# Kernel tuning notes

Hardware: AMD Instinct MI355X
Metric: run time of the kernel (lower is better)

Reference implementation:

```python
"""Hybrid decoder trunk: one Hymba-style layer of parallel head groups plus a convolutional gated MLP.

Each layer computes:
  h   = RMSNorm(x)
  [q_a,k_a,v_a,f_a, q_b,k_b,v_b] = h @ W_in          (one combined input projection)
  A   = forgetting attention (FoX) over 16 heads, data-dependent cumulative decay bias, causal,
        swept over 128-query blocks
  B   = LongNet-style dilated sliding-window attention over 16 heads: every head evaluates the three
        (window, dilation) patterns (128,1), (512,4), (2048,16) on stride-gathered keys (backwards only),
        with a shared T5 relative-position bias, and the three branch outputs are merged with weights
        proportional to their softmax denominators
  x   = x + concat(RMSNorm_a(A), RMSNorm_b(B)) @ W_out
  x   = x + W_down( silu(causal_dwconv3(x_n W_gate)) * (x_n W_val) ),  x_n = RMSNorm(x)
Final RMSNorm on the output.

Inputs:  x (BATCH, SEQ, D_MODEL) float32; per-layer weights stacked on a leading DEPTH axis;
         rel_bias_table (N_BUCKETS, N_HEADS_DIL) shared by all layers.
Output:  (BATCH, SEQ, D_MODEL).
"""
import math
import jax, jax.numpy as jnp
from jax import lax
import numpy as np

D_MODEL = 4096
BATCH = 1
SEQ = 8192
DEPTH = 1

HEAD_DIM = 128
N_HEADS_FOX = 16
N_HEADS_DIL = 16
FOX_WIDTH = N_HEADS_FOX * HEAD_DIM
DIL_WIDTH = N_HEADS_DIL * HEAD_DIM
MIX_WIDTH = FOX_WIDTH + DIL_WIDTH
IN_PROJ_WIDTH = 3 * FOX_WIDTH + N_HEADS_FOX + 3 * DIL_WIDTH
DILATED_PATTERNS = ((128, 1), (512, 4), (2048, 16))
N_BUCKETS = 32
MAX_DISTANCE = 2048
D_FF = 11008
CONV_WIDTH = 3
Q_BLOCK = 128
RMS_EPS = 1e-6


def _branch_offsets():
    offs = [np.arange(w // d + 1, dtype=np.int32) * d for (w, d) in DILATED_PATTERNS]
    lens = tuple(int(o.shape[0]) for o in offs)
    return np.concatenate(offs), lens


DIL_OFFSETS, DIL_BRANCH_LENS = _branch_offsets()


def rms_norm(x, g):
    xf = x.astype(jnp.float32)
    y = xf * lax.rsqrt(jnp.mean(xf * xf, axis=-1, keepdims=True) + RMS_EPS)
    return (y * g.astype(jnp.float32)).astype(x.dtype)


def t5_causal_bucket(dist):
    """T5 unidirectional relative-position bucket for non-negative distances."""
    max_exact = N_BUCKETS // 2
    d_f = jnp.maximum(dist, 1).astype(jnp.float32)
    large = max_exact + (jnp.log(d_f / max_exact) / math.log(MAX_DISTANCE / max_exact)
                         * (N_BUCKETS - max_exact)).astype(jnp.int32)
    large = jnp.minimum(large, N_BUCKETS - 1)
    return jnp.where(dist < max_exact, dist, large)


def to_heads(t, n_heads):
    b, s, _ = t.shape
    return t.reshape(b, s, n_heads, HEAD_DIM).transpose(0, 2, 1, 3)


def to_blocks(t):
    b, h, s = t.shape[:3]
    t = t.reshape((b, h, s // Q_BLOCK, Q_BLOCK) + t.shape[3:])
    return jnp.moveaxis(t, 2, 0)


def from_blocks(t):
    nb, b, h, q, hd = t.shape
    t = jnp.moveaxis(t, 0, 2).reshape(b, h, nb * q, hd)
    return t.transpose(0, 2, 1, 3).reshape(b, nb * q, h * hd)


def forgetting_attention(q, k, v, log_f):
    """q,k,v (B,H,S,hd); log_f (B,H,S) float32 log forget gates.
    logit[t,s] = q_t.k_s/sqrt(hd) + sum_{s<j<=t} log f_j, causal."""
    s_len = q.shape[2]
    scale = HEAD_DIM ** -0.5
    c = jnp.cumsum(log_f, axis=-1)
    key_pos = jnp.arange(s_len, dtype=jnp.int32)
    starts = jnp.arange(s_len // Q_BLOCK, dtype=jnp.int32) * Q_BLOCK

    def block(args):
        qb, cb, t0 = args
        logits = jnp.einsum('bhqd,bhkd->bhqk', qb, k).astype(jnp.float32) * scale
        logits = logits + cb[..., None] - c[:, :, None, :]
        q_pos = t0 + jnp.arange(Q_BLOCK, dtype=jnp.int32)
        mask = key_pos[None, :] <= q_pos[:, None]
        logits = jnp.where(mask, logits, -jnp.inf)
        p = jax.nn.softmax(logits, axis=-1)
        return jnp.einsum('bhqk,bhkd->bhqd', p.astype(v.dtype), v)

    out = lax.map(block, (to_blocks(q), to_blocks(c), starts))
    return from_blocks(out)


def dilated_attention(q, k, v, rel_bias_table):
    """q,k,v (B,H,S,hd). For each query t and each pattern (w,d) the keys are t, t-d, ..., t-w
    (gathered by stride); branch outputs are combined with weights s_i / sum_j s_j where s_i is
    the softmax denominator of branch i."""
    s_len = q.shape[2]
    scale = HEAD_DIM ** -0.5
    offsets = jnp.asarray(DIL_OFFSETS)
    bias = rel_bias_table[t5_causal_bucket(offsets)].astype(jnp.float32).T
    starts = jnp.arange(s_len // Q_BLOCK, dtype=jnp.int32) * Q_BLOCK

    def block(args):
        qb, t0 = args
        q_pos = t0 + jnp.arange(Q_BLOCK, dtype=jnp.int32)
        k_pos = q_pos[:, None] - offsets[None, :]
        valid = k_pos >= 0
        k_idx = jnp.maximum(k_pos, 0)
        kg = k[:, :, k_idx]
        vg = v[:, :, k_idx]
        logits = jnp.einsum('bhqd,bhqjd->bhqj', qb, kg).astype(jnp.float32) * scale
        logits = logits + bias[None, :, None, :]
        logits = jnp.where(valid, logits, -jnp.inf)
        outs, lses = [], []
        start = 0
        for n in DIL_BRANCH_LENS:
            l = logits[..., start:start + n]
            m = jnp.max(l, axis=-1, keepdims=True)
            p = jnp.exp(l - m)
            den = jnp.sum(p, axis=-1, keepdims=True)
            o = jnp.einsum('bhqj,bhqjd->bhqd', (p / den).astype(vg.dtype), vg[..., start:start + n, :])
            outs.append(o.astype(jnp.float32))
            lses.append(m + jnp.log(den))
            start += n
        w = jax.nn.softmax(jnp.concatenate(lses, axis=-1), axis=-1)
        o = sum(w[..., i:i + 1] * outs[i] for i in range(len(outs)))
        return o.astype(qb.dtype)

    out = lax.map(block, (to_blocks(q), starts))
    return from_blocks(out)


def causal_dwconv(h, w, b):
    """Depthwise causal conv over positions. h (B,S,F), w (CONV_WIDTH,F), b (F,)."""
    s_len = h.shape[1]
    hp = jnp.pad(h, ((0, 0), (CONV_WIDTH - 1, 0), (0, 0)))
    out = sum(hp[:, i:i + s_len, :] * w[i] for i in range(CONV_WIDTH))
    return out + b


def setup_inputs(seed: int = 0) -> dict:
    key = jax.random.key(seed)
    ks = jax.random.split(key, 16)
    f32 = jnp.float32
    nrm = lambda k, shape, s: jax.random.normal(k, shape, f32) * s
    return {
        "x": nrm(ks[0], (BATCH, SEQ, D_MODEL), 1.0),
        "attn_norm_g": 1.0 + nrm(ks[1], (DEPTH, D_MODEL), 0.02),
        "w_in": nrm(ks[2], (DEPTH, D_MODEL, IN_PROJ_WIDTH), D_MODEL ** -0.5),
        "fox_forget_b": 2.0 + nrm(ks[3], (DEPTH, N_HEADS_FOX), 0.1),
        "rel_bias_table": nrm(ks[4], (N_BUCKETS, N_HEADS_DIL), 0.1),
        "fox_out_norm_g": 1.0 + nrm(ks[5], (DEPTH, FOX_WIDTH), 0.02),
        "dil_out_norm_g": 1.0 + nrm(ks[6], (DEPTH, DIL_WIDTH), 0.02),
        "w_out": nrm(ks[7], (DEPTH, MIX_WIDTH, D_MODEL), MIX_WIDTH ** -0.5),
        "ffn_norm_g": 1.0 + nrm(ks[8], (DEPTH, D_MODEL), 0.02),
        "w_up": nrm(ks[9], (DEPTH, D_MODEL, 2 * D_FF), D_MODEL ** -0.5),
        "conv_w": nrm(ks[10], (DEPTH, CONV_WIDTH, D_FF), CONV_WIDTH ** -0.5),
        "conv_b": nrm(ks[11], (DEPTH, D_FF), 0.02),
        "w_down": nrm(ks[12], (DEPTH, D_FF, D_MODEL), D_FF ** -0.5),
        "final_norm_g": 1.0 + nrm(ks[13], (D_MODEL,), 0.02),
    }


def reference(x, attn_norm_g, w_in, fox_forget_b, rel_bias_table, fox_out_norm_g, dil_out_norm_g,
              w_out, ffn_norm_g, w_up, conv_w, conv_b, w_down, final_norm_g):
    c0 = 3 * FOX_WIDTH
    c1 = c0 + N_HEADS_FOX
    for l in range(DEPTH):
        h = rms_norm(x, attn_norm_g[l])
        proj = jnp.einsum('bsd,de->bse', h, w_in[l])
        q_a, k_a, v_a = (to_heads(t, N_HEADS_FOX) for t in jnp.split(proj[..., :c0], 3, axis=-1))
        f_logit = proj[..., c0:c1].astype(jnp.float32) + fox_forget_b[l].astype(jnp.float32)
        log_f = jax.nn.log_sigmoid(f_logit).transpose(0, 2, 1)
        q_b, k_b, v_b = (to_heads(t, N_HEADS_DIL) for t in jnp.split(proj[..., c1:], 3, axis=-1))

        out_a = forgetting_attention(q_a, k_a, v_a, log_f)
        out_b = dilated_attention(q_b, k_b, v_b, rel_bias_table)
        mixed = jnp.concatenate([rms_norm(out_a, fox_out_norm_g[l]),
                                 rms_norm(out_b, dil_out_norm_g[l])], axis=-1)
        x = x + jnp.einsum('bse,ed->bsd', mixed, w_out[l])

        hn = rms_norm(x, ffn_norm_g[l])
        up = jnp.einsum('bsd,df->bsf', hn, w_up[l])
        gate, val = up[..., :D_FF], up[..., D_FF:]
        gate = causal_dwconv(gate, conv_w[l], conv_b[l])
        x = x + jnp.einsum('bsf,fd->bsd', jax.nn.silu(gate) * val, w_down[l])
    return rms_norm(x, final_norm_g)
```

## Files before the change

kernel.hip:

```cpp
#include <hip/hip_runtime.h>
#include <hip/hip_bf16.h>
#include <hip/hip_cooperative_groups.h>
#include <cstdio>
#include <cstdint>
namespace cg = cooperative_groups;
namespace pg8 {
#define PG8_LAS __attribute__((address_space(3)))
typedef unsigned short bf16_t;
typedef short bf16x8 __attribute__((ext_vector_type(8)));
typedef float f32x4 __attribute__((ext_vector_type(4)));
typedef unsigned u32x4 __attribute__((ext_vector_type(4)));
constexpr int BM = 256, BK = 64, HALF = 128, HTB = HALF * BK * 2  , STAGE_BYTES = 8 * HTB, NXCD = 8, WGM = 8;

__host__ __device__ __forceinline__ int lds_byte(int r, int c) { const int st = (r >> 4) * 2 + (c >> 5), rr = r & 15, cc = c & 31, ob = rr * 64 + cc * 2; return st * 1024 + (ob ^ (((ob >> 9) & 1) << 5)); }
__host__ __device__ __forceinline__ void stage_rc(int b, int& R, int& C) { const int st = b / 1024, sb = b % 1024, swz = sb ^ (((sb >> 9) & 1) << 5); R = (st >> 1) * 16 + swz / 64; C = (st & 1) * 32 + (swz % 64) / 2; }
__host__ __device__ __forceinline__ int perm32(int rho) { const int n = rho >> 4, i = rho & 15; return 8 * (i >> 2) + 4 * n + (i & 3); }

struct Unit { int pm, pn; };
struct Gemm { const bf16_t* A; const bf16_t* Bt; int M, N, K; };

struct StaticOrder {
    int nM, nN, nwg, G, c, wgm;
    __host__ __device__ void init(int M, int N, int G_, int c_, int wgm_ = WGM) { nM = M / BM; nN = N / BM; nwg = nM * nN; G = G_; c = c_; wgm = wgm_; }
    __host__ __device__ bool next(int i, Unit& u) const {
// ... 24 lines not shown
                    *(u32x4*)(hb + (size_t)(row0 + ai * HALF + m * 16) * 128) = w; } }
        if (u.pn < 16) {
#pragma unroll
            for (int bj = 0; bj < 2; ++bj) { float mx = 0.f;
#pragma unroll
                for (int ai = 0; ai < 2; ++ai)
#pragma unroll
                    for (int m = 0; m < 4; ++m) { const f32x4 v0 = acc[ai][bj][m][0], v1 = acc[ai][bj][m][1];
                        float ss = (v0[0] * v0[0] + v0[1] * v0[1]) + (v0[2] * v0[2] + v0[3] * v0[3]) + (v1[0] * v1[0] + v1[1] * v1[1]) + (v1[2] * v1[2] + v1[3] * v1[3]);
                        ss += __shfl_xor(ss, 16); ss += __shfl_xor(ss, 32); mx = fmaxf(mx, ss); }
                mx = fmaxf(mx, __shfl_xor(mx, 1)); mx = fmaxf(mx, __shfl_xor(mx, 2)); mx = fmaxf(mx, __shfl_xor(mx, 4)); mx = fmaxf(mx, __shfl_xor(mx, 8));
                if (fr == 0 && fq == 0) atomicMax(norm4 + (2 * u.pn + bj) * 4 + wc, __float_as_uint(mx)); }
        }
    }
};
struct EpiRes {
    static constexpr bool PERM = false, AFTER_DRAIN = false;
    const float* base; float* out; int ldc;
    __device__ __forceinline__ void operator()(const f32x4 (&acc)[2][2][4][2], const Unit& u, int wr, int wc, int fr, int fq) const {
        const int col0 = u.pn * BM + wc * 32 + 4 * fq;
#pragma unroll
        for (int ai = 0; ai < 2; ++ai)
#pragma unroll
            for (int m = 0; m < 4; ++m) { const size_t off = (size_t)(u.pm * BM + ai * HALF + wr * 64 + m * 16 + fr) * ldc + col0;
#pragma unroll
                for (int bj = 0; bj < 2; ++bj)
#pragma unroll
                    for (int n = 0; n < 2; ++n) { const f32x4 bs = *(const f32x4*)(base + off + bj * HALF + n * 16); *(f32x4*)(out + off + bj * HALF + n * 16) = bs + acc[ai][bj][m][n]; }
                if (m & 1) asm volatile("" ::: "memory"); }
    }
};
struct EpiX1 {
    static constexpr bool PERM = false, AFTER_DRAIN = false;
    const float* base; bf16_t* xb; float* ssq; int ldc;
    __device__ __forceinline__ void operator()(const f32x4 (&acc)[2][2][4][2], const Unit& u, int wr, int wc, int fr, int fq) const {
        const int col0 = u.pn * BM + wc * 32 + 4 * fq;
#pragma unroll
        for (int ai = 0; ai < 2; ++ai) {
#pragma unroll
            for (int m = 0; m < 4; ++m) { const int row = u.pm * BM + ai * HALF + wr * 64 + m * 16 + fr; const size_t off = (size_t)row * ldc + col0; float s = 0.f;
#pragma unroll
                for (int bj = 0; bj < 2; ++bj)
#pragma unroll
                    for (int n = 0; n < 2; ++n) { const f32x4 v = *(const f32x4*)(base + off + bj * HALF + n * 16) + acc[ai][bj][m][n];
                        u32x2 w; w.x = cvt_pk_bf16(v[0], v[1]); w.y = cvt_pk_bf16(v[2], v[3]); *(u32x2*)(xb + off + bj * HALF + n * 16) = w; s += (v[0] * v[0] + v[1] * v[1]) + (v[2] * v[2] + v[3] * v[3]); }
                s += __shfl_xor(s, 16); s += __shfl_xor(s, 32);
                if (fq == 0) atomicAdd(ssq + row, s); }
            asm volatile("" ::: "memory"); }
    }
};
struct EpiX2 {
    static constexpr bool PERM = false, AFTER_DRAIN = false;
    bf16_t* xb; float* ssq; int ldc;
    __device__ __forceinline__ void operator()(const f32x4 (&acc)[2][2][4][2], const Unit& u, int wr, int wc, int fr, int fq) const {
        const int col0 = u.pn * BM + wc * 32 + 4 * fq;
#pragma unroll
        for (int ai = 0; ai < 2; ++ai) {
#pragma unroll
            for (int m = 0; m < 4; ++m) { const int row = u.pm * BM + ai * HALF + wr * 64 + m * 16 + fr; const size_t off = (size_t)row * ldc + col0; float s = 0.f;
#pragma unroll
                for (int bj = 0; bj < 2; ++bj)
#pragma unroll
                    for (int n = 0; n < 2; ++n) { bf16_t* p = xb + off + bj * HALF + n * 16; const u32x2 r = *(const u32x2*)p; f32x4 v;
                        v[0] = __uint_as_float(r.x << 16); v[1] = __uint_as_float(r.x & 0xffff0000u); v[2] = __uint_as_float(r.y << 16); v[3] = __uint_as_float(r.y & 0xffff0000u); v += acc[ai][bj][m][n];
                        u32x2 w; w.x = cvt_pk_bf16(v[0], v[1]); w.y = cvt_pk_bf16(v[2], v[3]); *(u32x2*)p = w; s += (v[0] * v[0] + v[1] * v[1]) + (v[2] * v[2] + v[3] * v[3]); }
                s += __shfl_xor(s, 16); s += __shfl_xor(s, 32);
                if (fq == 0) atomicAdd(ssq + row, s); }
            asm volatile("" ::: "memory"); }
    }
};
__device__ __forceinline__ float dpp_shr1(float cur, float prev) {
    const int o = __builtin_amdgcn_update_dpp(0, __builtin_bit_cast(int, prev), 0x121, 0xf, 0xf, false);
    return __builtin_bit_cast(float, __builtin_amdgcn_update_dpp(o, __builtin_bit_cast(int, cur), 0x111, 0xf, 0xf, false));
}
__device__ __forceinline__ float dpp_shr2(float cur, float prev) {
    const int o = __builtin_amdgcn_update_dpp(0, __builtin_bit_cast(int, prev), 0x122, 0xf, 0xf, false);
    return __builtin_bit_cast(float, __builtin_amdgcn_update_dpp(o, __builtin_bit_cast(int, cur), 0x112, 0xf, 0xf, false));
// ... 335 lines not shown
        if ((t) + 1 < NT) { SLOAD_H(Kh, Vh, rs, KBASE((t) + 1), kvo); SBAR(); }                                               \
        pv_tile<VB, SK>(o, vb0, pa0, pa1, pa2, pa3, ACT((t) - 1)); MASKT(PX0, PX1, (t)); PSM(PX0, PX1, mnX, alX, (t));                                        \
        __syncthreads();                                                                                                      \
        if ((t) + 1 < NT) { VMW(); SWRITE_H(SB); }                                                                          \
        RESC(alX); __syncthreads(); } while (0)
    for (int t = 1; t + 1 < NT; t += 2) {
        HALF_STEP(pB0, pB1, mnB, alB, pA0, pA1, alA, t, 1, 0, 0);
        HALF_STEP(pA0, pA1, mnA, alA, pB0, pB1, alB, t + 1, 0, 1, 1);
    }
    const bool even = (NT & 1) == 0;
    if (even) { SBAR(); QKT(1, pB0, pB1, NT - 1); SBAR(); }
    { const unsigned vo_ = (unsigned)(sr * nxt.rs + sc) * 2u; SLOAD_H(nxt.K, nxt.V, nxt.rs, kbn, vo_); } SBAR();
    { const char* qb_ = (const char*)(nxt.Q + (size_t)(wid * QBLK) * nxt.rs); const unsigned qv_ = (unsigned)(r32 * nxt.rs + hi * 8) * 2u;
#pragma unroll
      for (int d0 = 0; d0 < 8; ++d0) S.qr[d0] = gld8(qb_ + d0 * 32, qv_); }
    SBAR();
    FSM(pA0, pA1, alA, (even ? NT - 2 : NT - 1)); SBAR();
    pv_tile<0, SK>(o, vb0, pa0, pa1, pa2, pa3, ACT(even ? NT - 2 : NT - 1));
    if (even) { MASKT(pB0, pB1, NT - 1); PSM(pB0, pB1, mnB, alB, NT - 1); __syncthreads(); RESC(alB);
        FSM(pB0, pB1, alB, NT - 1); SBAR(); pv_tile<1, SK>(o, vb0, pa0, pa1, pa2, pa3, ACT(NT - 1)); }
    SBAR(); SEAM_K0();
    if (hi == 0) li_l[r32] = l_reg; asm volatile("s_waitcnt lgkmcnt(0)" ::: "memory");
    float rli[16];
#pragma unroll
    for (int r = 0; r < 16; ++r) rli[r] = __builtin_amdgcn_rcpf(li_l[crow(r, hi)]);
    int os_ = __builtin_amdgcn_readfirstlane(cur.os); asm volatile("" : "+s"(os_));
    bf16_t* Ow = cur.O + (size_t)(wid * QBLK) * os_; const unsigned ovo = (unsigned)(4 * hi * os_ + r32) * 2u;
#pragma unroll
    for (int r = 0; r < 16; ++r) { char* ob_ = (char*)(Ow + (size_t)((r & 3) + 8 * (r >> 2)) * os_);
#pragma unroll
        for (int d0 = 0; d0 < 4; ++d0) { const float v = o[d0][r] * rli[r];
            const float vn = __shfl_xor(v, 1);
            if ((r32 & 1) == 0) *(unsigned*)(ob_ + d0 * 64 + ovo) = cvtpk(v, vn); } }
    if (MODE == 1) { constexpr float C2 = 1.4426950408889634f * SCALE;
        if (hi == 0) cur.lse[(size_t)(wid * QBLK + r32) * cur.ls] = m_reg * C2 + __builtin_amdgcn_logf(l_reg); }
    __syncthreads();
#undef RESC
#undef KBASE
#undef ACT
#undef MASKT
#undef QKT
#undef PSM
#undef FSM
#undef SEAM_K0
#undef HALF_STEP
}
#undef ROWP
#undef VMW
#undef VMWN
#undef SLOAD_H
#undef SWRITE_HK
#undef SWRITE_HV
#undef SWRITE_H
#undef KSWZ
#undef SBAR
}
constexpr int SEQ = 8192, DM = 4096, NH = 16, HD = 128, FW = 2048, NQKV = 12288, INW = 12304, DFF = 11008, NUP = 22016;
constexpr float RMS_EPS = 1e-6f;
constexpr float INV_SCALE = 11.313708498984761f;
constexpr int NWAVES = 8;
constexpr size_t MiB = 1u << 20;
constexpr size_t WS_WIN = 0, WS_WF = 96 * MiB, WS_WOUT = 97 * MiB, WS_WUP = 129 * MiB, WS_WDN = 301 * MiB, WS_XN = 387 * MiB, WS_X1 = 453 * MiB, WS_ACT = 581 * MiB;
constexpr size_t WS_MISC = 753 * MiB, WS_CTL = WS_MISC + 3 * MiB, CTL_NORM = 64, CTL_SSQ = 4096, CTL_SSQ2 = 4096 + 32768, CTL_BAR = 4096 + 2 * 32768, CTL_BYTES = CTL_BAR + 16384;
constexpr size_t WS_LOGF = WS_MISC, WS_CNEG = WS_MISC + 1 * MiB, WS_TAB = WS_MISC + 2 * MiB, WS_GB = WS_MISC + 4 * MiB, WS_GF = WS_MISC + 16 * MiB, WS_VF = WS_MISC + 28 * MiB;
constexpr size_t WS_QKV = 817 * MiB, WS_OA = WS_QKV + 192 * MiB, WS_OB = WS_OA + 32 * MiB, WS_LSE = WS_OB + 96 * MiB, WS_MIX = WS_LSE + 2 * MiB, WS_END = WS_MIX + 64 * MiB;
static_assert((size_t)(SEQ / 64) * 2 * DFF * 4 <= 12 * MiB, "side buffers");
constexpr int EPI_SLOTS = 11;
constexpr int LDS_BYTES = 131072 + 1024 + EPI_SLOTS * 2048 + 1024;
static_assert(att::LDS_END <= 131072 + 8192, "attention LDS");
static_assert(8 * 16640 <= LDS_BYTES, "P0 transpose scratch");

#define LAS __attribute__((address_space(3)))
typedef unsigned short bf16;
typedef unsigned v4u __attribute__((ext_vector_type(4)));
typedef unsigned v2u __attribute__((ext_vector_type(2)));
typedef float f32x4 __attribute__((ext_vector_type(4)));
typedef short bf16x8 __attribute__((ext_vector_type(8)));
#define LDS_WAIT() asm volatile("s_waitcnt lgkmcnt(0)" ::: "memory")
__device__ __forceinline__ unsigned pk2(float lo, float hi) { unsigned r; asm volatile("v_cvt_pk_bf16_f32 %0, %1, %2" : "=v"(r) : "v"(lo), "v"(hi)); return r; }
__device__ __forceinline__ float bflo(unsigned u) { return __uint_as_float(u << 16); }
__device__ __forceinline__ float bfhi(unsigned u) { return __uint_as_float(u & 0xffff0000u); }
__device__ __forceinline__ float wave_sum(float v) {
#pragma unroll
    for (int o = 1; o < 64; o <<= 1) v += __shfl_xor(v, o);
    return v;
}
typedef float f32x2 __attribute__((ext_vector_type(2)));
__device__ __forceinline__ void tr_item(const float* W, size_t ldw, int Kdim, bf16* WT, LAS float* scr, int k0, int lane, const float* gk = nullptr) {
    const float* wp = W + (size_t)(k0 + (lane >> 5)) * ldw + 2 * (lane & 31); f32x2 v[32];
#pragma unroll
    for (int i = 0; i < 32; ++i) v[i] = *(const f32x2*)(wp + (size_t)(2 * i) * ldw);
#pragma unroll
    for (int i = 0; i < 32; ++i) { LAS float* d = scr + (2 * i + (lane >> 5)) * 65 + 2 * (lane & 31); d[0] = v[i].x; d[1] = v[i].y; }
    const int c = lane & 7;
    f32x4 g0 = {1.f, 1.f, 1.f, 1.f}, g1 = g0; if (gk) { g0 = *(const f32x4*)(gk + k0 + 8 * c); g1 = *(const f32x4*)(gk + k0 + 8 * c + 4); }
    LDS_WAIT(); asm volatile("" ::: "memory");
// ... 54 lines not shown
        } else { while (xb_ld(bar + XB_REL(x)) < r) __builtin_amdgcn_s_sleep(1); }
        __builtin_amdgcn_fence(__ATOMIC_ACQUIRE, "agent");
        asm volatile("s_waitcnt vmcnt(0)" ::: "memory");
    }
    __syncthreads();
}
struct Args { const float* in[14]; float* out; unsigned char* ws; int ph_lo, ph_hi; };
enum { I_X = 0, I_ANG, I_WIN, I_FB, I_RBT, I_FOG, I_DOG, I_WOUT, I_FNG, I_WUP, I_CW, I_CB, I_WDN, I_FING };
constexpr int N_PHASES = 11;
constexpr int DN_KB_SPLIT = 129;
#define PROBE_FOX 1
#define PROBE_DIL 1
#ifndef PROBE_PH
#define PROBE_PH -1
#endif

__global__ void __launch_bounds__(NWAVES * 64, 2) hymba_fwd(Args args) {
    extern __shared__ __attribute__((aligned(16))) unsigned char lds[];
    cg::grid_group grid = cg::this_grid();
    const int wave = __builtin_amdgcn_readfirstlane((int)threadIdx.x >> 6);
    const int G = gridDim.x; const int bx = blockIdx.x; const int vcu = (G % 8 == 0) ? (bx % 8) * (G / 8) + bx / 8 : bx;
    const int gw = vcu * NWAVES + wave, NGW = G * NWAVES;
    unsigned char* ws = args.ws;
    bf16* WinT = (bf16*)(ws + WS_WIN); bf16* WfT = (bf16*)(ws + WS_WF); bf16* WoutT = (bf16*)(ws + WS_WOUT); bf16* WupT = (bf16*)(ws + WS_WUP); bf16* WdnT = (bf16*)(ws + WS_WDN);
    bf16* XN = (bf16*)(ws + WS_XN); float* X1 = (float*)(ws + WS_X1); bf16* ACT = (bf16*)(ws + WS_ACT);
    int* JLO = (int*)(ws + WS_TAB + 65536); float* LOGF = (float*)(ws + WS_LOGF); float* CNEG = (float*)(ws + WS_CNEG); float* TAB = (float*)(ws + WS_TAB);
    float* GB = (float*)(ws + WS_GB); float* GF = (float*)(ws + WS_GF); float* VF = (float*)(ws + WS_VF);
    bf16* QKV = (bf16*)(ws + WS_QKV); bf16* OA = (bf16*)(ws + WS_OA); bf16* OB = (bf16*)(ws + WS_OB); float* LSE = (float*)(ws + WS_LSE); bf16* MIX = (bf16*)(ws + WS_MIX);
    const int lo = args.ph_lo, hi_ph = args.ph_hi;
#define IN(k) (lo <= (k) && (k) < hi_ph)
#define REP(k) ((PROBE_PH == (k)) ? 2 : 1)
    unsigned* gbar = (unsigned*)(ws + WS_CTL + CTL_BAR);
    const unsigned xid = xcc_id(); if (threadIdx.x == 0) (void)xb_add(gbar + XB_CEN(xid), 1u);
    unsigned xb_nloc = 1u, xb_nx = 1u; unsigned* NORM = (unsigned*)(ws + WS_CTL + CTL_NORM); float* SSQ = (float*)(ws + WS_CTL + CTL_SSQ); float* SSQ2 = (float*)(ws + WS_CTL + CTL_SSQ2);
    unsigned nbar = 0;
#define SEAM(k) do { if (IN(k) && IN((k) + 1)) { if ((k) == 0) { asm volatile("s_waitcnt vmcnt(0) lgkmcnt(0)" ::: "memory");     \
        grid.sync(); xb_nx = 0u; for (unsigned j_ = 0; j_ < 16u; ++j_) { const unsigned c_ = xb_ld(gbar + XB_CEN(j_)); xb_nx += c_ ? 1u : 0u; if (j_ == xid) xb_nloc = c_; } \
        xb_nloc = (unsigned)__builtin_amdgcn_readfirstlane((int)xb_nloc); xb_nx = (unsigned)__builtin_amdgcn_readfirstlane((int)xb_nx); \
        ++nbar; grid_barrier(gbar, nbar, xid, xb_nloc, xb_nx, (int)threadIdx.x); }   \
      else if ((k) != 2 && (k) != 5) { ++nbar; grid_barrier(gbar, nbar, xid, xb_nloc, xb_nx, wave * 64 + lane_id_v()); } } } while (0)

    if (IN(0)) for (int rep_ = 0; rep_ < REP(0); ++rep_) {
        const int tid = threadIdx.x, lane = tid & 63;
        LAS float* scr = (LAS float*)((LAS unsigned char*)lds + wave * 16640);
        constexpr int KB4 = DM / 64;
        constexpr int I_IN = KB4 * (NQKV / 64), I_OUT = KB4 * (DM / 64);
        constexpr int I_DNB = ((DFF / 64) - DN_KB_SPLIT) * (DM / 64); constexpr int NITEMS = I_IN + I_OUT + I_DNB;
        for (int it = gw; it < NITEMS; it += NGW) {
            int r = it;
            if (r < I_IN) { const int nblk = NQKV / 64, kb = r / nblk, nb = r % nblk; const int n0 = nb * 64; const int src = n0 < 6144 ? n0 : n0 + 16;
                tr_item(args.in[I_WIN] + src, INW, DM, WinT + (size_t)n0 * DM, scr, kb * 64, lane); continue; } r -= I_IN;
            if (r < I_OUT) { const int nblk = DM / 64, kb = r / nblk, nb = r % nblk;
                tr_item(args.in[I_WOUT] + nb * 64, DM, DM, WoutT + (size_t)(nb * 64) * DM, scr, kb * 64, lane); continue; } r -= I_OUT;
            { const int nblk = DM / 64, kb = DN_KB_SPLIT + r / nblk, nb = r % nblk;
                tr_item(args.in[I_WDN] + nb * 64, DM, DFF, WdnT + (size_t)(nb * 64) * DFF, scr, kb * 64, lane); }
        }
        for (int m = gw; m < SEQ; m += NGW) rms_row_bf16(args.in[I_X] + (size_t)m * DM, args.in[I_ANG], XN + (size_t)m * DM, lane);
        for (int item = gw; item < 16 * (DM / 64); item += NGW) { const int j = item & 15, k = (item >> 4) * 64 + lane;
            const float v = args.in[I_WIN][(size_t)k * INW + 6144 + j]; WfT[(size_t)j * DM + k] = (bf16)(pk2(v, v) & 0xffffu); }
        for (int idx = bx * (NWAVES * 64) + tid; idx < 48 * 132; idx += G * NWAVES * 64) { const int t = idx / 132, i = idx % 132, br = t / 16, h = t % 16;
            float v = 0.f; if (i <= 128) { const int dil = br == 0 ? 1 : (br == 1 ? 4 : 16); v = args.in[I_RBT][t5_bucket((128 - i) * dil) * 16 + h] * INV_SCALE; }
            TAB[idx] = v; }
    }
    SEAM(0);
    if (IN(1)) for (int rep_ = 0; rep_ < REP(1); ++rep_) {
        pg8::Gemm g{XN, WinT, SEQ, NQKV, DM}; pg8::StaticOrder S; S.init(SEQ, NQKV, G, bx);
        pg8::EpiQKV E{QKV, SEQ, NORM};
        const int lane = lane_id_v(), tid = wave * 64 + lane;
        pg8::gemm_phase<pg8::EpiQKV, pg8::StaticOrder, true, true>((LAS unsigned char*)lds, g, S, E, tid);
        for (int task = bx; task < SEQ / 32; task += G) {
            const int t0 = task * 32, row = lane & 15, quad = lane >> 4;
            const bf16* ap = XN + (size_t)(t0 + row) * DM + wave * 512 + quad * 8; const bf16* bp = WfT + (size_t)row * DM + wave * 512 + quad * 8;
            f32x4 acc0 = {0.f, 0.f, 0.f, 0.f}, acc1 = acc0;
#pragma unroll
            for (int k0 = 0; k0 < 512; k0 += 32) { const bf16x8 a0 = *(const bf16x8*)(ap + k0), a1 = *(const bf16x8*)(ap + (size_t)16 * DM + k0), b = *(const bf16x8*)(bp + k0);
                acc0 = __builtin_amdgcn_mfma_f32_16x16x32_bf16(a0, b, acc0, 0, 0, 0); acc1 = __builtin_amdgcn_mfma_f32_16x16x32_bf16(a1, b, acc1, 0, 0, 0); }
            LAS f32x4* red = (LAS f32x4*)lds;
            red[wave * 128 + lane] = acc0; red[wave * 128 + 64 + lane] = acc1;
            __syncthreads();
            if (wave == 0) {
#pragma unroll
                for (int w = 1; w < 8; ++w) { acc0 += red[w * 128 + lane]; acc1 += red[w * 128 + 64 + lane]; }
                const int h = lane & 15; const float fb = args.in[I_FB][h];
#pragma unroll
                for (int j = 0; j < 4; ++j) { const float x0 = acc0[j] + fb, x1 = acc1[j] + fb;
                    LOGF[(size_t)h * SEQ + t0 + quad * 4 + j] = fminf(x0, 0.f) - log1pf(expf(-fabsf(x0)));
// ... 3 lines not shown
        }
    }
    SEAM(1);
    SEAM(2);
    if (IN(3)) for (int rep_ = 0; rep_ < REP(3); ++rep_) {
        char* al = (char*)lds; const int tid = wave * 64 + lane_id_v();
        for (int i = tid; i < 48 * 132; i += NWAVES * 64) ((float*)(al + att::LDS_DTAB))[i] = TAB[i];
        __syncthreads();
        att::Seam S;
        if (vcu < 256) {
            const int L_ = vcu; const int h_ = L_ >> 4, pr_ = L_ & 15, lane_ = tid & 63;
            float* cbl = (float*)(al + att::LDS_BIAS); float* wsum = (float*)(al + 2 * att::SHM_V + 2 * att::SHM_K);
            { const f32x4* lf = (const f32x4*)(LOGF + (size_t)h_ * SEQ + tid * 16); f32x4 v[4]; float p[16]; float run = 0.f;
#pragma unroll
              for (int i = 0; i < 4; ++i) v[i] = lf[i];
#pragma unroll
              for (int i = 0; i < 4; ++i) { run += v[i].x; p[4 * i] = run; run += v[i].y; p[4 * i + 1] = run; run += v[i].z; p[4 * i + 2] = run; run += v[i].w; p[4 * i + 3] = run; }
              float inc = run;
#pragma unroll
              for (int o = 1; o < 64; o <<= 1) { const float t_ = __shfl_up(inc, o); if (lane_ >= o) inc += t_; }
              if (lane_ == 63) wsum[wave] = inc;
              __syncthreads();
              float off = inc - run;
              for (int w = 0; w < wave; ++w) off += wsum[w];
#pragma unroll
              for (int i = 0; i < 4; ++i) { f32x4 o; o.x = -(off + p[4 * i]) * INV_SCALE; o.y = -(off + p[4 * i + 1]) * INV_SCALE; o.z = -(off + p[4 * i + 2]) * INV_SCALE; o.w = -(off + p[4 * i + 3]) * INV_SCALE; ((f32x4*)cbl)[tid * 4 + i] = o; }
              __syncthreads(); }
            float qn2 = 0.f, kn2 = 0.f;
#pragma unroll
            for (int w = 0; w < 4; ++w) { qn2 += __uint_as_float(NORM[h_ * 4 + w]); kn2 += __uint_as_float(NORM[(16 + h_) * 4 + w]); }
            const float thr = (34.f + 2.02f * sqrtf(qn2 * kn2) * att::SCALE) * INV_SCALE;
#define FOX_REF(R, pass) do { const int qb_ = (pass) ? 31 - pr_ : pr_; \
            R.Q = QKV + ((size_t)(0 * 16 + h_) * SEQ + (size_t)qb_ * 256) * 128; R.K = QKV + (size_t)(1 * 16 + h_) * SEQ * 128; R.V = QKV + (size_t)(2 * 16 + h_) * SEQ * 128; \
            R.O = OA + (size_t)qb_ * 256 * FW + h_ * 128; R.lse = nullptr; R.gb = nullptr; R.P0 = qb_ * 256; R.rs = 128; R.os = FW; R.ls = 0; R.tab = 0; \
            { const float lim_ = cbl[R.P0] - thr; const int nt_ = R.P0 >> 6; int cnt_ = 0; \
              for (int b_ = 0; b_ < nt_; b_ += 64) { const int j_ = b_ + lane_; const bool sk_ = (j_ < nt_) && (cbl[64 * (j_ < nt_ ? j_ : 0) + 63] <= lim_); cnt_ += __popcll(__ballot(sk_)); } R.jlo = cnt_; } } while (0)
            att::BlockRef cur, nxt; FOX_REF(cur, 0); att::attn_prime(cur, al, S, tid);
            FOX_REF(nxt, 1); att::attn_block<0>(cur, nxt, al, S, tid); cur = nxt;
            att::attn_block<0>(cur, cur, al, S, tid);
#undef FOX_REF
        }
        { const int per = (1536 + G - 1) / G; const int L0 = vcu * per; const int L1 = (L0 + per < 1536) ? L0 + per : 1536;
#define DIL_REF(R, L) do { const int h_ = (L) / 96, rem_ = (L) % 96, br_ = rem_ >> 5, idx_ = rem_ & 31; const int dil_ = br_ == 0 ? 1 : (br_ == 1 ? 4 : 16); const int nq_ = 32 / dil_; \
            const int cls_ = idx_ / nq_, qb_ = idx_ % nq_; const size_t tok0_ = (size_t)cls_ + (size_t)qb_ * 256 * dil_; \
            R.Q = QKV + ((size_t)(3 * 16 + h_) * SEQ + tok0_) * 128; R.K = QKV + ((size_t)(4 * 16 + h_) * SEQ + cls_) * 128; R.V = QKV + ((size_t)(5 * 16 + h_) * SEQ + cls_) * 128; \
            R.O = OB + ((size_t)br_ * SEQ + tok0_) * FW + h_ * 128; R.lse = LSE + (size_t)(br_ * 16 + h_) * SEQ + (size_t)cls_ * (SEQ / dil_) + (size_t)qb_ * 256; R.gb = nullptr; R.P0 = qb_ * 256; R.rs = 128 * dil_; R.os = FW * dil_; R.ls = 1;     \
            { const int lowk_ = qb_ * 256 - 128; R.jlo = lowk_ > 0 ? lowk_ / 64 : 0; } R.tab = att::LDS_DTAB + (br_ * 16 + h_) * att::DTAB_STRIDE; } while (0)
          if (L0 < L1) { att::BlockRef cur, nxt; DIL_REF(cur, L0); att::attn_prime(cur, al, S, tid);
            const int nd = (L1 - L0) * PROBE_DIL;
            for (int i = 0; i < nd; ++i) { if (i + 1 < nd) DIL_REF(nxt, L0 + (i + 1) % (L1 - L0)); else nxt = cur; att::attn_block<1>(cur, nxt, al, S, tid); cur = nxt; } }
#undef DIL_REF
        }
    }
    SEAM(3);
    if (IN(4)) for (int rep_ = 0; rep_ < REP(4); ++rep_) {
        const float* ga = args.in[I_FOG]; const float* gd = args.in[I_DOG]; const int lane = lane_id_v();
        for (int t = gw; t < SEQ; t += NGW) {
            { const v4u* oa = (const v4u*)(OA + (size_t)t * FW) + lane; v4u raw[4]; float ss = 0.f;
#pragma unroll
              for (int j = 0; j < 4; ++j) { raw[j] = oa[64 * j];
#pragma unroll
                  for (int e = 0; e < 4; ++e) { const float a = bflo(raw[j][e]), b = bfhi(raw[j][e]); ss += a * a + b * b; } }
              const float r = rsqrtf(wave_sum(ss) * (1.f / FW) + RMS_EPS);
#pragma unroll
              for (int j = 0; j < 4; ++j) { const int col = 8 * (lane + 64 * j); const f32x4 g0 = *(const f32x4*)(ga + col), g1 = *(const f32x4*)(ga + col + 4); v4u w;
                  w.x = pk2(bflo(raw[j].x) * r * g0.x, bfhi(raw[j].x) * r * g0.y); w.y = pk2(bflo(raw[j].y) * r * g0.z, bfhi(raw[j].y) * r * g0.w);
                  w.z = pk2(bflo(raw[j].z) * r * g1.x, bfhi(raw[j].z) * r * g1.y); w.w = pk2(bflo(raw[j].w) * r * g1.z, bfhi(raw[j].w) * r * g1.w);
                  *(v4u*)(MIX + (size_t)t * DM + col) = w; } }
            { float v[4][8]; float ss = 0.f;
#pragma unroll
              for (int j = 0; j < 4; ++j) { const int col = 8 * (lane + 64 * j), h = col >> 7;
                  const float l0 = LSE[(size_t)(0 * 16 + h) * SEQ + t], l1 = LSE[(size_t)(1 * 16 + h) * SEQ + (size_t)(t & 3) * (SEQ / 4) + (t >> 2)], l2 = LSE[(size_t)(2 * 16 + h) * SEQ + (size_t)(t & 15) * (SEQ / 16) + (t >> 4)];
                  const float mx = fmaxf(l0, fmaxf(l1, l2)); float w0 = __builtin_amdgcn_exp2f(l0 - mx), w1 = __builtin_amdgcn_exp2f(l1 - mx), w2 = __builtin_amdgcn_exp2f(l2 - mx);
                  const float inv = 1.f / (w0 + w1 + w2); w0 *= inv; w1 *= inv; w2 *= inv;
                  const v4u a = *(const v4u*)(OB + ((size_t)0 * SEQ + t) * FW + col), b = *(const v4u*)(OB + ((size_t)1 * SEQ + t) * FW + col), c = *(const v4u*)(OB + ((size_t)2 * SEQ + t) * FW + col);
#pragma unroll
                  for (int e = 0; e < 4; ++e) { v[j][2 * e] = w0 * bflo(a[e]) + w1 * bflo(b[e]) + w2 * bflo(c[e]); v[j][2 * e + 1] = w0 * bfhi(a[e]) + w1 * bfhi(b[e]) + w2 * bfhi(c[e]);
                      ss += v[j][2 * e] * v[j][2 * e] + v[j][2 * e + 1] * v[j][2 * e + 1]; } }
              const float r = rsqrtf(wave_sum(ss) * (1.f / FW) + RMS_EPS);
#pragma unroll
              for (int j = 0; j < 4; ++j) { const int col = 8 * (lane + 64 * j); const f32x4 g0 = *(const f32x4*)(gd + col), g1 = *(const f32x4*)(gd + col + 4); v4u w;
                  w.x = pk2(v[j][0] * r * g0.x, v[j][1] * r * g0.y); w.y = pk2(v[j][2] * r * g0.z, v[j][3] * r * g0.w); w.z = pk2(v[j][4] * r * g1.x, v[j][5] * r * g1.y); w.w = pk2(v[j][6] * r * g1.z, v[j][7] * r * g1.w);
                  *(v4u*)(MIX + (size_t)t * DM + FW + col) = w; } }
        }
    }
    SEAM(4);
    if (IN(5)) for (int rep_ = 0; rep_ < REP(5); ++rep_) {
        pg8::Gemm g{MIX, WoutT, SEQ, DM, DM}; pg8::StaticOrder S; S.init(SEQ, DM, G, bx);
        pg8::EpiX1 E{args.in[I_X], XN, SSQ, DM};
        pg8::gemm_phase<pg8::EpiX1, pg8::StaticOrder, true, true>((LAS unsigned char*)lds, g, S, E, wave * 64 + lane_id_v());
    }
    SEAM(5);
    if (IN(6)) for (int rep_ = 0; rep_ < REP(6); ++rep_) {
        const int lane = lane_id_v(); LAS float* scr = (LAS float*)((LAS unsigned char*)lds + wave * 16640);
        constexpr int I_UP = (DM / 64) * (NUP / 64);
        for (int r = gw; r < I_UP; r += NGW) { const int nblk = NUP / 64, kb = r / nblk, nb = r % nblk; const int n0 = nb * 64;
            const int f = n0 < DFF ? n0 : n0 - DFF; const int drow = 256 * (f >> 7) + (f & 127) + (n0 < DFF ? 0 : 128);
            tr_item(args.in[I_WUP] + n0, NUP, DM, WupT + (size_t)drow * DM, scr, kb * 64, lane, args.in[I_FNG]); }
    }
    SEAM(6);
    if (IN(7)) for (int rep_ = 0; rep_ < REP(7); ++rep_) {
        pg8::Gemm g{XN, WupT, SEQ, NUP, DM}; pg8::StaticOrder S; S.init(SEQ, NUP, G, bx);
        LAS float* rsL = (LAS float*)((LAS unsigned char*)lds + 131072); LAS float* cwL = rsL + 256;
        int pm0 = -1, pn0 = 0, nslot = 0;
        { const int tid_ = wave * 64 + lane_id_v(); pg8::Unit u0, ui;
          if (S.next(0, u0)) { pm0 = u0.pm; pn0 = u0.pn; nslot = 1;
            for (int i = 1; i < EPI_SLOTS && S.next(i, ui); ++i) { if (ui.pm != pm0 || ui.pn != pn0 + 4 * i) break; nslot = i + 1; }
            if (tid_ < 256) rsL[tid_] = rsqrtf(SSQ[pm0 * 256 + tid_] * (1.0f / 4096.0f) + 1e-6f);
            const int arr = tid_ >> 7, c = tid_ & 127;
            for (int i = 0; i < nslot; ++i) { const int col = (pn0 + 4 * i) * 128 + c; cwL[i * 512 + tid_] = arr < 3 ? args.in[I_CW][(size_t)arr * DFF + col] : args.in[I_CB][col]; } }
          __syncthreads(); }
        pg8::EpiGate E{ACT, DFF, args.in[I_CW], args.in[I_CB], GB, GF, VF, SSQ, rsL, cwL, pm0, pn0, nslot};
        pg8::gemm_phase<pg8::EpiGate, pg8::StaticOrder, true, true>((LAS unsigned char*)lds, g, S, E, wave * 64 + lane_id_v());
        { const int nwg = (SEQ / 256) * (NUP / 256), rem = nwg % G, first = rem ? rem : 0, nconv = rem ? G - rem : G;
          if (bx >= first) { const int lane = lane_id_v(); LAS float* scr = (LAS float*)((LAS unsigned char*)lds + wave * 16640);
            constexpr int I_DN = DN_KB_SPLIT * (DM / 64);
            for (int r = (bx - first) * NWAVES + wave; r < I_DN; r += nconv * NWAVES) { const int nblk = DM / 64, kb = r / nblk, nb = r % nblk;
                tr_item(args.in[I_WDN] + nb * 64, DM, DFF, WdnT + (size_t)(nb * 64) * DFF, scr, kb * 64, lane); } } }
    }
    SEAM(7);
    if (IN(8)) for (int rep_ = 0; rep_ < REP(8); ++rep_) {
        const float* cw = args.in[I_CW]; const float* cb = args.in[I_CB];
// ... 69 lines not shown
```

Before: 3.092 ms.

## Fuse FoX output RMSNorm into attention epilogue and out-projection GEMM

The forgetting-attention kernel now writes its output straight into the MIX buffer and atomically accumulates per-row sums of squares into a new SSQA buffer. The RMSNorm gains are folded into the transposed W_out rows, and the row rsqrt is applied to the accumulator in the out-projection epilogue. This removes the separate pass that read OA, normalised it and wrote MIX. To make the row scale factor out of the GEMM, the dilated half is pre-multiplied by the FoX row norm so the shared epilogue scale cancels for it. This adds atomics in the attention epilogue and a slight numeric change from rounding the unnormalised values to bf16.

Measured after the change: 3.087 ms (median of 2 runs). About the same (-0.2%).

```diff
diff --git a/kernel.hip b/kernel.hip
--- a/kernel.hip
+++ b/kernel.hip
@@ -80,17 +80,17 @@
 };
 struct EpiX1 {
     static constexpr bool PERM = false, AFTER_DRAIN = false;
-    const float* base; bf16_t* xb; float* ssq; int ldc;
+    const float* base; bf16_t* xb; float* ssq; int ldc; const float* ssqa;
     __device__ __forceinline__ void operator()(const f32x4 (&acc)[2][2][4][2], const Unit& u, int wr, int wc, int fr, int fq) const {
         const int col0 = u.pn * BM + wc * 32 + 4 * fq;
 #pragma unroll
         for (int ai = 0; ai < 2; ++ai) {
 #pragma unroll
-            for (int m = 0; m < 4; ++m) { const int row = u.pm * BM + ai * HALF + wr * 64 + m * 16 + fr; const size_t off = (size_t)row * ldc + col0; float s = 0.f;
+            for (int m = 0; m < 4; ++m) { const int row = u.pm * BM + ai * HALF + wr * 64 + m * 16 + fr; const size_t off = (size_t)row * ldc + col0; float s = 0.f; const float ra = rsqrtf(ssqa[row] * (1.0f / 2048.0f) + 1e-6f);
 #pragma unroll
                 for (int bj = 0; bj < 2; ++bj)
 #pragma unroll
-                    for (int n = 0; n < 2; ++n) { const f32x4 v = *(const f32x4*)(base + off + bj * HALF + n * 16) + acc[ai][bj][m][n];
+                    for (int n = 0; n < 2; ++n) { const f32x4 v = *(const f32x4*)(base + off + bj * HALF + n * 16) + acc[ai][bj][m][n] * ra;
                         u32x2 w; w.x = cvt_pk_bf16(v[0], v[1]); w.y = cvt_pk_bf16(v[2], v[3]); *(u32x2*)(xb + off + bj * HALF + n * 16) = w; s += (v[0] * v[0] + v[1] * v[1]) + (v[2] * v[2] + v[3] * v[3]); }
                 s += __shfl_xor(s, 16); s += __shfl_xor(s, 32);
                 if (fq == 0) atomicAdd(ssq + row, s); }
@@ -492,6 +492,14 @@
         for (int d0 = 0; d0 < 4; ++d0) { const float v = o[d0][r] * rli[r];
             const float vn = __shfl_xor(v, 1);
             if ((r32 & 1) == 0) *(unsigned*)(ob_ + d0 * 64 + ovo) = cvtpk(v, vn); } }
+    if (MODE == 0) {
+#pragma unroll
+        for (int r = 0; r < 16; ++r) { float ss = 0.f;
+#pragma unroll
+            for (int d0 = 0; d0 < 4; ++d0) { const float v = o[d0][r] * rli[r]; ss += v * v; }
+            ss += __shfl_xor(ss, 1); ss += __shfl_xor(ss, 2); ss += __shfl_xor(ss, 4); ss += __shfl_xor(ss, 8); ss += __shfl_xor(ss, 16);
+            if (r32 == 0) atomicAdd(cur.lse + (wid * QBLK + crow(r, hi)), ss); }
+    }
     if (MODE == 1) { constexpr float C2 = 1.4426950408889634f * SCALE;
         if (hi == 0) cur.lse[(size_t)(wid * QBLK + r32) * cur.ls] = m_reg * C2 + __builtin_amdgcn_logf(l_reg); }
     __syncthreads();
@@ -521,7 +529,7 @@
 constexpr int NWAVES = 8;
 constexpr size_t MiB = 1u << 20;
 constexpr size_t WS_WIN = 0, WS_WF = 96 * MiB, WS_WOUT = 97 * MiB, WS_WUP = 129 * MiB, WS_WDN = 301 * MiB, WS_XN = 387 * MiB, WS_X1 = 453 * MiB, WS_ACT = 581 * MiB;
-constexpr size_t WS_MISC = 753 * MiB, WS_CTL = WS_MISC + 3 * MiB, CTL_NORM = 64, CTL_SSQ = 4096, CTL_SSQ2 = 4096 + 32768, CTL_BAR = 4096 + 2 * 32768, CTL_BYTES = CTL_BAR + 16384;
+constexpr size_t WS_MISC = 753 * MiB, WS_CTL = WS_MISC + 3 * MiB, CTL_NORM = 64, CTL_SSQ = 4096, CTL_SSQ2 = 4096 + 32768, CTL_BAR = 4096 + 2 * 32768, CTL_SSQA = CTL_BAR + 16384, CTL_BYTES = CTL_SSQA + 32768;
 constexpr size_t WS_LOGF = WS_MISC, WS_CNEG = WS_MISC + 1 * MiB, WS_TAB = WS_MISC + 2 * MiB, WS_GB = WS_MISC + 4 * MiB, WS_GF = WS_MISC + 16 * MiB, WS_VF = WS_MISC + 28 * MiB;
 constexpr size_t WS_QKV = 817 * MiB, WS_OA = WS_QKV + 192 * MiB, WS_OB = WS_OA + 32 * MiB, WS_LSE = WS_OB + 96 * MiB, WS_MIX = WS_LSE + 2 * MiB, WS_END = WS_MIX + 64 * MiB;
 static_assert((size_t)(SEQ / 64) * 2 * DFF * 4 <= 12 * MiB, "side buffers");
@@ -642,7 +650,7 @@
 #define REP(k) ((PROBE_PH == (k)) ? 2 : 1)
     unsigned* gbar = (unsigned*)(ws + WS_CTL + CTL_BAR);
     const unsigned xid = xcc_id(); if (threadIdx.x == 0) (void)xb_add(gbar + XB_CEN(xid), 1u);
-    unsigned xb_nloc = 1u, xb_nx = 1u; unsigned* NORM = (unsigned*)(ws + WS_CTL + CTL_NORM); float* SSQ = (float*)(ws + WS_CTL + CTL_SSQ); float* SSQ2 = (float*)(ws + WS_CTL + CTL_SSQ2);
+    unsigned xb_nloc = 1u, xb_nx = 1u; unsigned* NORM = (unsigned*)(ws + WS_CTL + CTL_NORM); float* SSQ = (float*)(ws + WS_CTL + CTL_SSQ); float* SSQ2 = (float*)(ws + WS_CTL + CTL_SSQ2); float* SSQA = (float*)(ws + WS_CTL + CTL_SSQA);
     unsigned nbar = 0;
 #define SEAM(k) do { if (IN(k) && IN((k) + 1)) { if ((k) == 0) { asm volatile("s_waitcnt vmcnt(0) lgkmcnt(0)" ::: "memory");     \
         grid.sync(); xb_nx = 0u; for (unsigned j_ = 0; j_ < 16u; ++j_) { const unsigned c_ = xb_ld(gbar + XB_CEN(j_)); xb_nx += c_ ? 1u : 0u; if (j_ == xid) xb_nloc = c_; } \
@@ -661,7 +669,7 @@
             if (r < I_IN) { const int nblk = NQKV / 64, kb = r / nblk, nb = r % nblk; const int n0 = nb * 64; const int src = n0 < 6144 ? n0 : n0 + 16;
                 tr_item(args.in[I_WIN] + src, INW, DM, WinT + (size_t)n0 * DM, scr, kb * 64, lane); continue; } r -= I_IN;
             if (r < I_OUT) { const int nblk = DM / 64, kb = r / nblk, nb = r % nblk;
-                tr_item(args.in[I_WOUT] + nb * 64, DM, DM, WoutT + (size_t)(nb * 64) * DM, scr, kb * 64, lane); continue; } r -= I_OUT;
+                tr_item(args.in[I_WOUT] + nb * 64, DM, DM, WoutT + (size_t)(nb * 64) * DM, scr, kb * 64, lane, (kb * 64 < FW) ? args.in[I_FOG] : args.in[I_DOG] - FW); continue; } r -= I_OUT;
             { const int nblk = DM / 64, kb = DN_KB_SPLIT + r / nblk, nb = r % nblk;
                 tr_item(args.in[I_WDN] + nb * 64, DM, DFF, WdnT + (size_t)(nb * 64) * DFF, scr, kb * 64, lane); }
         }
@@ -731,7 +739,7 @@
             const float thr = (34.f + 2.02f * sqrtf(qn2 * kn2) * att::SCALE) * INV_SCALE;
 #define FOX_REF(R, pass) do { const int qb_ = (pass) ? 31 - pr_ : pr_; \
             R.Q = QKV + ((size_t)(0 * 16 + h_) * SEQ + (size_t)qb_ * 256) * 128; R.K = QKV + (size_t)(1 * 16 + h_) * SEQ * 128; R.V = QKV + (size_t)(2 * 16 + h_) * SEQ * 128; \
-            R.O = OA + (size_t)qb_ * 256 * FW + h_ * 128; R.lse = nullptr; R.gb = nullptr; R.P0 = qb_ * 256; R.rs = 128; R.os = FW; R.ls = 0; R.tab = 0; \
+            R.O = MIX + (size_t)qb_ * 256 * DM + h_ * 128; R.lse = SSQA + qb_ * 256; R.gb = nullptr; R.P0 = qb_ * 256; R.rs = 128; R.os = DM; R.ls = 1; R.tab = 0; \
             { const float lim_ = cbl[R.P0] - thr; const int nt_ = R.P0 >> 6; int cnt_ = 0; \
               for (int b_ = 0; b_ < nt_; b_ += 64) { const int j_ = b_ + lane_; const bool sk_ = (j_ < nt_) && (cbl[64 * (j_ < nt_ ? j_ : 0) + 63] <= lim_); cnt_ += __popcll(__ballot(sk_)); } R.jlo = cnt_; } } while (0)
             att::BlockRef cur, nxt; FOX_REF(cur, 0); att::attn_prime(cur, al, S, tid);
@@ -755,17 +763,6 @@
     if (IN(4)) for (int rep_ = 0; rep_ < REP(4); ++rep_) {
         const float* ga = args.in[I_FOG]; const float* gd = args.in[I_DOG]; const int lane = lane_id_v();
         for (int t = gw; t < SEQ; t += NGW) {
-            { const v4u* oa = (const v4u*)(OA + (size_t)t * FW) + lane; v4u raw[4]; float ss = 0.f;
-#pragma unroll
-              for (int j = 0; j < 4; ++j) { raw[j] = oa[64 * j];
-#pragma unroll
-                  for (int e = 0; e < 4; ++e) { const float a = bflo(raw[j][e]), b = bfhi(raw[j][e]); ss += a * a + b * b; } }
-              const float r = rsqrtf(wave_sum(ss) * (1.f / FW) + RMS_EPS);
-#pragma unroll
-              for (int j = 0; j < 4; ++j) { const int col = 8 * (lane + 64 * j); const f32x4 g0 = *(const f32x4*)(ga + col), g1 = *(const f32x4*)(ga + col + 4); v4u w;
-                  w.x = pk2(bflo(raw[j].x) * r * g0.x, bfhi(raw[j].x) * r * g0.y); w.y = pk2(bflo(raw[j].y) * r * g0.z, bfhi(raw[j].y) * r * g0.w);
-                  w.z = pk2(bflo(raw[j].z) * r * g1.x, bfhi(raw[j].z) * r * g1.y); w.w = pk2(bflo(raw[j].w) * r * g1.z, bfhi(raw[j].w) * r * g1.w);
-                  *(v4u*)(MIX + (size_t)t * DM + col) = w; } }
             { float v[4][8]; float ss = 0.f;
 #pragma unroll
               for (int j = 0; j < 4; ++j) { const int col = 8 * (lane + 64 * j), h = col >> 7;
@@ -776,17 +773,17 @@
 #pragma unroll
                   for (int e = 0; e < 4; ++e) { v[j][2 * e] = w0 * bflo(a[e]) + w1 * bflo(b[e]) + w2 * bflo(c[e]); v[j][2 * e + 1] = w0 * bfhi(a[e]) + w1 * bfhi(b[e]) + w2 * bfhi(c[e]);
                       ss += v[j][2 * e] * v[j][2 * e] + v[j][2 * e + 1] * v[j][2 * e + 1]; } }
-              const float r = rsqrtf(wave_sum(ss) * (1.f / FW) + RMS_EPS);
-#pragma unroll
-              for (int j = 0; j < 4; ++j) { const int col = 8 * (lane + 64 * j); const f32x4 g0 = *(const f32x4*)(gd + col), g1 = *(const f32x4*)(gd + col + 4); v4u w;
-                  w.x = pk2(v[j][0] * r * g0.x, v[j][1] * r * g0.y); w.y = pk2(v[j][2] * r * g0.z, v[j][3] * r * g0.w); w.z = pk2(v[j][4] * r * g1.x, v[j][5] * r * g1.y); w.w = pk2(v[j][6] * r * g1.z, v[j][7] * r * g1.w);
+              const float r = rsqrtf(wave_sum(ss) * (1.f / FW) + RMS_EPS) * sqrtf(SSQA[t] * (1.f / FW) + RMS_EPS);
+#pragma unroll
+              for (int j = 0; j < 4; ++j) { const int col = 8 * (lane + 64 * j); v4u w;
+                  w.x = pk2(v[j][0] * r, v[j][1] * r); w.y = pk2(v[j][2] * r, v[j][3] * r); w.z = pk2(v[j][4] * r, v[j][5] * r); w.w = pk2(v[j][6] * r, v[j][7] * r);
                   *(v4u*)(MIX + (size_t)t * DM + FW + col) = w; } }
         }
     }
     SEAM(4);
     if (IN(5)) for (int rep_ = 0; rep_ < REP(5); ++rep_) {
         pg8::Gemm g{MIX, WoutT, SEQ, DM, DM}; pg8::StaticOrder S; S.init(SEQ, DM, G, bx);
-        pg8::EpiX1 E{args.in[I_X], XN, SSQ, DM};
+        pg8::EpiX1 E{args.in[I_X], XN, SSQ, DM, SSQA};
         pg8::gemm_phase<pg8::EpiX1, pg8::StaticOrder, true, true>((LAS unsigned char*)lds, g, S, E, wave * 64 + lane_id_v());
     }
     SEAM(5);
```
